# Optimization experiments

Hardware: AMD Instinct MI355X
Metric: run time of the kernel (lower is better)

## Reference

```python
import jax
import jax.numpy as jnp
from jax import lax
import numpy as np

D_MODEL = 4096
BATCH = 4
SEQ = 2048
DEPTH = 2

HEAD_DIM = 128
D_MIX = D_MODEL
D_RG = D_MIX // 4
D_NSA = D_MIX // 2
D_HG = D_MIX - D_RG - D_NSA

RG_BLOCKS = D_RG // HEAD_DIM
RG_CONV = 4
RG_C = 8.0

NSA_HEADS = D_NSA // HEAD_DIM
NSA_KV = 2
NSA_GROUP = NSA_HEADS // NSA_KV
CMP_LEN = 32
CMP_STRIDE = 16
CMP_HIDDEN = 256
SEL_LEN = 64
SEL_TOPN = 16
WINDOW = 512
Q_BLOCK = 64

HG_HEADS = D_HG // HEAD_DIM
HG_CHUNK = 64

ALPHA = (2.0 * DEPTH) ** 0.25
BETA = (8.0 * DEPTH) ** -0.25
ADA_SCALE = 0.1
LN_EPS = 1e-5
RMS_EPS = 1e-6
NEG_INF = -1e30
FORCE_SCORE = 1e9

KV_COLS = 2 * NSA_KV * HEAD_DIM
IN_SIZES = (D_RG, D_RG,
            D_NSA, KV_COLS, KV_COLS, KV_COLS, 3 * NSA_HEADS, D_NSA,
            D_HG, D_HG, D_HG, D_HG)
N_IN = sum(IN_SIZES)


def _layer_norm(x, g, b):
    xf = x.astype(jnp.float32)
    mu = jnp.mean(xf, axis=-1, keepdims=True)
    var = jnp.mean(jnp.square(xf - mu), axis=-1, keepdims=True)
    return ((xf - mu) * lax.rsqrt(var + LN_EPS)).astype(x.dtype) * g + b


def _masked_softmax(logits, valid):
    p = jax.nn.softmax(jnp.where(valid, logits, NEG_INF), axis=-1)
    return p * valid


def _alibi_slopes():
    h = np.arange(1, NSA_HEADS + 1, dtype=np.float32)
    s = np.power(np.float32(2.0), -8.0 * h / NSA_HEADS).astype(np.float32)
    return jnp.asarray(s.reshape(NSA_KV, NSA_GROUP))


def _causal_dwconv(x, w, b):
    T = x.shape[1]
    xp = jnp.pad(x, ((0, 0), (RG_CONV - 1, 0), (0, 0)))
    y = b
    for j in range(RG_CONV):
        y = y + xp[:, j:j + T] * w[j]
    return y


def _rg_lru(x, w_a, b_a, w_x, b_x, lam):
    B, T, _ = x.shape
    xb = x.reshape(B, T, RG_BLOCKS, HEAD_DIM)
    r = jax.nn.sigmoid(jnp.einsum('btnd,nde->btne', xb, w_a).reshape(B, T, D_RG) + b_a)
    i = jax.nn.sigmoid(jnp.einsum('btnd,nde->btne', xb, w_x).reshape(B, T, D_RG) + b_x)
    log_a = (-RG_C * jax.nn.softplus(-lam) * r).astype(jnp.float32)
    a = jnp.exp(log_a)
    mult = jnp.sqrt(-jnp.expm1(2.0 * log_a))
    mult = mult.at[:, 0].set(1.0)
    bx = mult * (i * x).astype(jnp.float32)

    def combine(left, right):
        a_l, b_l = left
        a_r, b_r = right
        return a_l * a_r, a_r * b_l + b_r

    _, h = lax.associative_scan(combine, (a, bx), axis=1)
    return h.astype(x.dtype)


def _nsa(q, kv_c, kv_s, kv_w, gate_logits, pe_k, pe_v, w1_k, w2_k, w1_v, w2_v):
    B, T, _ = q.shape
    dt = q.dtype
    f32 = jnp.float32
    G, R, D = NSA_KV, NSA_GROUP, HEAD_DIM
    scale = D ** -0.5
    slopes = _alibi_slopes()
    qh = q.reshape(B, T, G, R, D)

    def kv_split(kv):
        k, v = jnp.split(kv, 2, axis=-1)
        return k.reshape(B, T, G, D), v.reshape(B, T, G, D)

    kc, vc = kv_split(kv_c)
    ks, vs = kv_split(kv_s)
    kw, vw = kv_split(kv_w)
    t_pos = jnp.arange(T)

    n_cmp = (T - CMP_LEN) // CMP_STRIDE + 1
    cmp_idx = np.arange(n_cmp)[:, None] * CMP_STRIDE + np.arange(CMP_LEN)[None, :]

    def compress(k, pe, w1, w2):
        blk = k[:, cmp_idx] + pe[:, None, :]
        blk = blk.transpose(0, 1, 3, 2, 4).reshape(B, n_cmp, G, CMP_LEN * D)
        return jax.nn.silu(blk @ w1) @ w2

    k_cmp = compress(kc, pe_k, w1_k, w2_k)
    v_cmp = compress(vc, pe_v, w1_v, w2_v)
    cmp_end = jnp.asarray(cmp_idx[:, -1])
    d_cmp = (t_pos[:, None] - cmp_end[None, :]).astype(f32)
    lg_cmp = (jnp.einsum('btgrd,bjgd->bgrtj', qh, k_cmp).astype(f32) * scale
              - slopes[None, :, :, None, None] * d_cmp)
    p_cmp = _masked_softmax(lg_cmp, d_cmp >= 0)
    o_cmp = jnp.einsum('bgrtj,bjgd->btgrd', p_cmp.astype(dt), v_cmp)

    n_sel = T // SEL_LEN
    top_n = min(SEL_TOPN, n_sel)
    s_c = np.arange(n_cmp) * CMP_STRIDE
    s_s = np.arange(n_sel) * SEL_LEN
    overlap = np.clip(np.minimum(s_c[:, None] + CMP_LEN, s_s[None, :] + SEL_LEN)
                      - np.maximum(s_c[:, None], s_s[None, :]), 0, None).astype(np.float32) / CMP_LEN
    imp = jnp.einsum('bgrtj,jn->bgtn', p_cmp, jnp.asarray(overlap))
    n_ids = jnp.arange(n_sel)
    cur = t_pos // SEL_LEN
    future = jnp.asarray(s_s)[None, :] > t_pos[:, None]
    forced = (n_ids[None, :] == 0) | (n_ids[None, :] == cur[:, None]) | (n_ids[None, :] == cur[:, None] - 1)
    imp = jnp.where(future, NEG_INF, jnp.where(forced, FORCE_SCORE, imp))
    _, sel_idx = lax.top_k(imp, top_n)

    n_qb = T // Q_BLOCK
    q_blocks = qh.reshape(B, n_qb, Q_BLOCK, G, R, D).transpose(1, 0, 2, 3, 4, 5)
    idx_blocks = sel_idx.reshape(B, G, n_qb, Q_BLOCK, top_n).transpose(2, 0, 1, 3, 4)
    ks_blk = ks.reshape(B, n_sel, SEL_LEN, G, D).transpose(0, 3, 1, 2, 4)
    vs_blk = vs.reshape(B, n_sel, SEL_LEN, G, D).transpose(0, 3, 1, 2, 4)
    kw_pad = jnp.pad(kw, ((0, 0), (WINDOW, 0), (0, 0), (0, 0)))
    vw_pad = jnp.pad(vw, ((0, 0), (WINDOW, 0), (0, 0), (0, 0)))
    b_ix = jnp.arange(B)[:, None, None, None]
    g_ix = jnp.arange(G)[None, :, None, None]
    n_keys = top_n * SEL_LEN

    def block_fn(args):
        qb, idx, qb_i = args
        q0 = qb_i * Q_BLOCK
        tq = q0 + jnp.arange(Q_BLOCK)
        kg = ks_blk[b_ix, g_ix, idx]
        vg = vs_blk[b_ix, g_ix, idx]
        pos = idx[..., None] * SEL_LEN + jnp.arange(SEL_LEN)
        d_sel = (tq[None, None, :, None, None] - pos).reshape(B, G, 1, Q_BLOCK, n_keys).astype(f32)
        lg = jnp.einsum('bqgrd,bgqnld->bgrqnl', qb, kg).reshape(B, G, R, Q_BLOCK, n_keys).astype(f32) * scale
        p_sel = _masked_softmax(lg - slopes[None, :, :, None, None] * d_sel, d_sel >= 0)
        o_sel = jnp.einsum('bgrqk,bgqkd->bqgrd', p_sel.astype(dt), vg.reshape(B, G, Q_BLOCK, n_keys, D))
        kwin = lax.dynamic_slice_in_dim(kw_pad, q0, WINDOW + Q_BLOCK, axis=1)
        vwin = lax.dynamic_slice_in_dim(vw_pad, q0, WINDOW + Q_BLOCK, axis=1)
        kpos = q0 - WINDOW + jnp.arange(WINDOW + Q_BLOCK)
        d_win = tq[:, None] - kpos[None, :]
        valid = (d_win >= 0) & (d_win < WINDOW) & (kpos[None, :] >= 0)
        lw = (jnp.einsum('bqgrd,bkgd->bgrqk', qb, kwin).astype(f32) * scale
              - slopes[None, :, :, None, None] * d_win.astype(f32))
        p_win = _masked_softmax(lw, valid)
        o_win = jnp.einsum('bgrqk,bkgd->bqgrd', p_win.astype(dt), vwin)
        return o_sel, o_win

    o_sel, o_win = lax.map(block_fn, (q_blocks, idx_blocks, jnp.arange(n_qb)))
    o_sel = o_sel.transpose(1, 0, 2, 3, 4, 5).reshape(B, T, G, R, D)
    o_win = o_win.transpose(1, 0, 2, 3, 4, 5).reshape(B, T, G, R, D)

    g = jax.nn.sigmoid(gate_logits.reshape(B, T, G, R, 3))
    o = g[..., 0:1] * o_cmp + g[..., 1:2] * o_sel + g[..., 2:3] * o_win
    return o.reshape(B, T, D_NSA)


def _hgrn2(q, f_logit, v, out_gate, lb, norm_g):
    B, T, _ = q.shape
    dt = q.dtype
    f32 = jnp.float32
    n_ch = T // HG_CHUNK
    z = f_logit.astype(f32)
    lb = lb.astype(f32)
    log_f = jnp.logaddexp(jnp.log(lb), jnp.log1p(-lb) + jax.nn.log_sigmoid(z))
    k = (1.0 - lb) * jax.nn.sigmoid(-z)
    qs = jax.nn.silu(q.astype(f32))

    def chunks(a):
        return a.reshape(B, n_ch, HG_CHUNK, HG_HEADS, HEAD_DIM).transpose(1, 0, 2, 3, 4)

    qc, kc, vc, lfc = chunks(qs), chunks(k), chunks(v.astype(f32)), chunks(log_f)
    causal = jnp.tril(jnp.ones((HG_CHUNK, HG_CHUNK), dtype=bool))

    def step(S, inp):
        q_, k_, v_, lf = inp
        b = jnp.cumsum(lf, axis=1)
        b_last = b[:, -1]
        o_inter = jnp.einsum('bthk,bhkv->bthv', q_ * jnp.exp(b), S)
        diff = b[:, :, None] - b[:, None, :]
        decay = jnp.exp(jnp.where(causal[None, :, :, None, None], diff, -jnp.inf))
        A = jnp.einsum('bthk,btshk->bhts', q_, decay * k_[:, None])
        o_intra = jnp.einsum('bhts,bshv->bthv', A, v_)
        S = S * jnp.exp(b_last)[..., None] + jnp.einsum('bshk,bshv->bhkv', k_ * jnp.exp(b_last[:, None] - b), v_)
        return S, o_inter + o_intra

    S0 = jnp.zeros((B, HG_HEADS, HEAD_DIM, HEAD_DIM), f32)
    _, o = lax.scan(step, S0, (qc, kc, vc, lfc))
    o = o.transpose(1, 0, 2, 3, 4).reshape(B, T, HG_HEADS, HEAD_DIM)
    o = o * lax.rsqrt(jnp.mean(o * o, axis=-1, keepdims=True) + RMS_EPS) * norm_g.astype(f32)
    return (o.reshape(B, T, D_HG) * jax.nn.silu(out_gate.astype(f32))).astype(dt)


def setup_inputs(seed: int = 0) -> dict:
    key = jax.random.key(seed)
    ks = jax.random.split(key, 24)
    f32 = jnp.float32

    def nrm(k, shape, s):
        return jax.random.normal(k, shape, f32) * s

    a0 = jax.random.uniform(ks[11], (DEPTH, D_RG), f32, 0.9, 0.999) ** (1.0 / RG_C)
    return {
        "x": nrm(ks[0], (BATCH, SEQ, D_MODEL), 1.0),
        "c": nrm(ks[1], (BATCH, D_MODEL), 1.0),
        "w_ada": nrm(ks[2], (DEPTH, D_MODEL, 3 * D_MODEL), ADA_SCALE * D_MODEL ** -0.5),
        "b_ada": nrm(ks[3], (DEPTH, 3 * D_MODEL), 0.02),
        "w_in": nrm(ks[4], (DEPTH, D_MODEL, N_IN), D_MODEL ** -0.5),
        "rg_conv_w": nrm(ks[5], (DEPTH, RG_CONV, D_RG), RG_CONV ** -0.5),
        "rg_conv_b": nrm(ks[6], (DEPTH, D_RG), 0.02),
        "rg_w_a": nrm(ks[7], (DEPTH, RG_BLOCKS, HEAD_DIM, HEAD_DIM), HEAD_DIM ** -0.5),
        "rg_b_a": nrm(ks[8], (DEPTH, D_RG), 0.02),
        "rg_w_x": nrm(ks[9], (DEPTH, RG_BLOCKS, HEAD_DIM, HEAD_DIM), HEAD_DIM ** -0.5),
        "rg_b_x": nrm(ks[10], (DEPTH, D_RG), 0.02),
        "rg_lambda": jnp.log(a0) - jnp.log1p(-a0),
        "nsa_pe_k": nrm(ks[12], (DEPTH, CMP_LEN, HEAD_DIM), 0.1),
        "nsa_pe_v": nrm(ks[13], (DEPTH, CMP_LEN, HEAD_DIM), 0.1),
        "nsa_cmp_w1_k": nrm(ks[14], (DEPTH, CMP_LEN * HEAD_DIM, CMP_HIDDEN), (CMP_LEN * HEAD_DIM) ** -0.5),
# ... rest of the reference not shown
```

## Files before the change

kernel.hip:

```cpp
#include <hip/hip_runtime.h>
#include <cstdio>
#include <cstdint>
#define MK_SPLIT 0
#define PROBE_DUP -1
namespace pg8 {
#define PG8_LAS __attribute__((address_space(3)))
typedef unsigned short bf16_t;
typedef short bf16x8 __attribute__((ext_vector_type(8)));
typedef float f32x4 __attribute__((ext_vector_type(4)));
typedef unsigned u32x4 __attribute__((ext_vector_type(4)));
constexpr int BM = 256, BK = 64, HALF = 128, HTB = HALF * BK * 2  , STAGE_BYTES = 8 * HTB, NXCD = 8, WGM = 8;

__host__ __device__ __forceinline__ int lds_byte(int r, int c) { const int st = (r >> 4) * 2 + (c >> 5), rr = r & 15, cc = c & 31, ob = rr * 64 + cc * 2; return st * 1024 + (ob ^ (((ob >> 9) & 1) << 5)); }
__host__ __device__ __forceinline__ void stage_rc(int b, int& R, int& C) { const int st = b / 1024, sb = b % 1024, swz = sb ^ (((sb >> 9) & 1) << 5); R = (st >> 1) * 16 + swz / 64; C = (st & 1) * 32 + (swz % 64) / 2; }
__host__ __device__ __forceinline__ int perm32(int rho) { const int n = rho >> 4, i = rho & 15; return 8 * (i >> 2) + 4 * n + (i & 3); }

struct Unit { int pm, pn; };
struct Gemm { const bf16_t* A; const bf16_t* Bt; int M, N, K; };

struct StaticOrder {
    int nM, nN, nwg, G, c;
    __host__ __device__ void init(int M, int N, int G_, int c_) { nM = M / BM; nN = N / BM; nwg = nM * nN; G = G_; c = c_; }
    __host__ __device__ bool next(int i, Unit& u) const {
        const long L = (long)i * G + c; if (L >= nwg) return false;
// ... 187 lines not shown
constexpr size_t WS_U    = 266 * MiB;
constexpr size_t WS_P    = 330 * MiB;
constexpr size_t WS_XRES = 518 * MiB;
constexpr size_t WS_V    = 646 * MiB;
constexpr size_t WS_YCAT = 774 * MiB;
constexpr size_t WS_OACC = 838 * MiB;
constexpr size_t WS_HS   = 902 * MiB;
constexpr size_t WS_HDEC = 966 * MiB;
constexpr size_t WS_RGSA = 967 * MiB;
constexpr size_t WS_RGSH = 967 * MiB + 512 * 1024;
constexpr size_t WS_RGC  = 968 * MiB;
constexpr size_t WS_KCMP = 969 * MiB;
constexpr size_t WS_VCMP = 969 * MiB + 256 * 1024;
constexpr size_t WS_SEL  = 970 * MiB;
constexpr size_t WS_END  = 972 * MiB;

constexpr int CW_TMO = 0;
constexpr int CW_BAR = 4096;
constexpr int CW_Q = 8192;

constexpr int RING_BYTES = 131072;
constexpr int LDSCTL_OFF = 143360, MISC_OFF = LDSCTL_OFF + 320;
constexpr int LDS_BYTES = 147456;
constexpr int NWAVES = 8;

#define GAS __attribute__((address_space(1)))
#define LAS __attribute__((address_space(3)))
typedef unsigned short bf16;
typedef unsigned v4u __attribute__((ext_vector_type(4)));
typedef unsigned v2u __attribute__((ext_vector_type(2)));
typedef float f32x4 __attribute__((ext_vector_type(4)));
typedef float f32x16 __attribute__((ext_vector_type(16)));
typedef short bf16x8 __attribute__((ext_vector_type(8)));
typedef short s16x4 __attribute__((ext_vector_type(4)));
typedef GAS unsigned gu32;
#define RLX_AGENT __ATOMIC_RELAXED, __HIP_MEMORY_SCOPE_AGENT
#define LDS_WAIT() asm volatile("s_waitcnt lgkmcnt(0)" ::: "memory")
#define VM_WAIT() asm volatile("s_waitcnt vmcnt(0)" ::: "memory")
#define SBAR() __builtin_amdgcn_sched_barrier(0)
__device__ __forceinline__ unsigned f2bf(float f) { unsigned u = __builtin_bit_cast(unsigned, f); return (u + 0x7fffu + ((u >> 16) & 1u)) >> 16; }
__device__ __forceinline__ unsigned pk2(float lo, float hi) { return f2bf(lo) | (f2bf(hi) << 16); }
__device__ __forceinline__ float bf2f(unsigned h) { return __builtin_bit_cast(float, h << 16); }
__device__ __forceinline__ float bflo(unsigned w) { return __builtin_bit_cast(float, w << 16); }
__device__ __forceinline__ float bfhi(unsigned w) { return __builtin_bit_cast(float, w & 0xffff0000u); }
__device__ __forceinline__ float sigm(float x) { return 1.0f / (1.0f + __expf(-x)); }
__device__ __forceinline__ float silu(float x) { return x / (1.0f + __expf(-x)); }
__device__ __forceinline__ int crow(int r, int hi) { return (r & 3) + 8 * (r >> 2) + 4 * hi; }
__device__ __forceinline__ unsigned cvtpk(float lo, float hi) { unsigned r; asm volatile("v_cvt_pk_bf16_f32 %0, %1, %2" : "=v"(r) : "v"(lo), "v"(hi)); return r; }
__device__ __forceinline__ float wave_sum(float v) {
#pragma unroll
    for (int o = 1; o < 64; o <<= 1) v += __shfl_xor(v, o);
    return v;
}
#define XB_TMO      128
#define XB_XCNT(j)  (256  + 64 * (j))
#define XB_XSUB(j)  (1280 + 64 * (j))
#define XB_XGEN(j)  (2304 + 64 * (j))
#define XB_TOP      3328
#define XB_TOPGEN   3392
#define XCD_BAR_WORDS 3456
#define XB_SPIN_CAP (1u << 18)

__device__ __forceinline__ unsigned xb_ld(unsigned* p)              { return __hip_atomic_load(p, __ATOMIC_RELAXED, __HIP_MEMORY_SCOPE_AGENT); }
__device__ __forceinline__ unsigned xb_add(unsigned* p, unsigned v) { return __hip_atomic_fetch_add(p, v, __ATOMIC_RELAXED, __HIP_MEMORY_SCOPE_AGENT); }
__device__ __forceinline__ unsigned xb_xcc_id() { return (unsigned)__builtin_amdgcn_s_getreg((3 << 11) | 20) & 0xFu; }
#define XB_SPIN(cond, bar) do { unsigned _sp = 0; while (cond) { __builtin_amdgcn_s_sleep(1); \
    if ((++_sp & 255u) == 0u) { if (xb_ld(&(bar)[XB_TMO])) break; if (_sp > XB_SPIN_CAP) { atomicAdd(&(bar)[XB_TMO], 1u); break; } } } } while (0)

struct XcdBarrier {
    unsigned* bar; unsigned x;
    volatile LAS unsigned* st;
};

__device__ __forceinline__ XcdBarrier xcd_barrier_post(unsigned* bar, volatile LAS unsigned* st) {
    XcdBarrier b; b.bar = bar; b.x = xb_xcc_id(); b.st = st;
    if (threadIdx.x == 0) (void)xb_add(&bar[XB_XCNT(b.x)], 1u);
    return b;
}
__device__ __forceinline__ void xcd_barrier_complete(unsigned* bar, unsigned x, unsigned& nloc, unsigned& nx) {
    const unsigned G = gridDim.x * gridDim.y * gridDim.z;
    unsigned sum, cnt, mine, sp = 0u;
    for (;;) {
        sum = 0u; cnt = 0u; mine = 0u;
#pragma unroll
        for (unsigned j = 0; j < 16; ++j) { const unsigned c = xb_ld(&bar[XB_XCNT(j)]); sum += c; cnt += (c > 0u) ? 1u : 0u; mine = (j == x) ? c : mine; }
        if (sum == G) break;
        __builtin_amdgcn_s_sleep(1);
        if ((++sp & 255u) == 0u) { if (xb_ld(&bar[XB_TMO])) break; if (sp > XB_SPIN_CAP) { atomicAdd(&bar[XB_TMO], 1u); break; } }
    }
    nloc = mine > 0u ? mine : 1u; nx = cnt > 0u ? cnt : 1u;
}

__device__ __forceinline__ void xcd_barrier(const XcdBarrier& b) {
    asm volatile("s_waitcnt vmcnt(0)" ::: "memory");
    __syncthreads();
    if (threadIdx.x == 0) {
        unsigned* bar = b.bar;
        __builtin_amdgcn_s_waitcnt(0);
        unsigned nloc = b.st[0], nx = b.st[1];
        if (nloc == 0u) { xcd_barrier_complete(bar, b.x, nloc, nx); b.st[0] = nloc; b.st[1] = nx; }
        const unsigned old = xb_add(&bar[XB_XSUB(b.x)], 1u);
        const unsigned gen = old / nloc;
        if (old + 1u == (gen + 1u) * nloc) {
            __builtin_amdgcn_fence(__ATOMIC_RELEASE, "agent");
            asm volatile("s_waitcnt vmcnt(0)" ::: "memory");
            const unsigned og = xb_add(&bar[XB_TOP], 1u);
            const unsigned tg = og / nx;
            if (og + 1u == (tg + 1u) * nx) xb_add(&bar[XB_TOPGEN], 1u);
            else XB_SPIN(xb_ld(&bar[XB_TOPGEN]) == tg, bar);
            __builtin_amdgcn_fence(__ATOMIC_ACQUIRE, "agent");
            xb_add(&bar[XB_XGEN(b.x)], 1u);
            asm volatile("s_waitcnt vmcnt(0)" ::: "memory");
        } else {
            XB_SPIN(xb_ld(&bar[XB_XGEN(b.x)]) == gen, bar);
            __builtin_amdgcn_fence(__ATOMIC_ACQUIRE, "agent");
            asm volatile("s_waitcnt vmcnt(0)" ::: "memory");
        }
    }
    __syncthreads();
}

struct Frame {
    LAS unsigned char* lds;
    volatile LAS unsigned* MISC;
    gu32* ctl;
    int tid, lane, wave, vcu, G;
    unsigned char* ws; float* out;
    const float* const* in;
};
__device__ __forceinline__ bf16* ws_bf(const Frame& F, size_t off) { return (bf16*)(F.ws + off); }
__device__ __forceinline__ float* ws_f(const Frame& F, size_t off) { return (float*)(F.ws + off); }

__device__ __forceinline__ int launder_u(int v) { asm volatile("" : "+v"(v)); return __builtin_amdgcn_readfirstlane(v); }
template <class T> __device__ __forceinline__ T* launder_p(T* p) { const unsigned long long a = (unsigned long long)p;
    const unsigned lo = (unsigned)launder_u((int)(unsigned)a), hi = (unsigned)launder_u((int)(unsigned)(a >> 32)); return (T*)(((unsigned long long)hi << 32) | lo); }
__device__ __forceinline__ void launder(Frame& F) {
    F.ws = launder_p(F.ws); F.out = launder_p(F.out); F.ctl = (gu32*)launder_p((unsigned*)F.ctl);
    F.G = launder_u(F.G); F.vcu = launder_u(F.vcu);
    { const unsigned lb = (unsigned)launder_u((int)(unsigned)(uintptr_t)F.lds); F.lds = (LAS unsigned char*)(uintptr_t)lb; F.MISC = (volatile LAS unsigned*)(F.lds + MISC_OFF); }
    { int t = threadIdx.x; asm volatile("" : "+v"(t)); F.tid = t; F.lane = t & 63; F.wave = __builtin_amdgcn_readfirstlane(t >> 6); }
}

__device__ __forceinline__ int q_next(Frame& F, int qid) {
    __syncthreads();
    if (F.tid == 0) F.MISC[0] = __hip_atomic_fetch_add(F.ctl + CW_Q + 64 * qid, 1u, RLX_AGENT);
    __syncthreads();
    return (int)F.MISC[0];
}

__device__ __forceinline__ int win_src_col(int np) { return np < 5632 ? np : (np < 11776 ? np + 48 : (np < 11824 ? np - 11776 + 5632 : -1)); }
template <int MODE>
__device__ __forceinline__ void transpose_item(const float* W, int K, int N, bf16* WT, LAS float* scr, int kb, int nb, int lane) {
    const int k0 = 64 * kb, n0 = 64 * nb, rr = lane >> 4, cq = lane & 15;
    int nsrc = n0 + 4 * cq; if (MODE == 1) nsrc = win_src_col(nsrc);
    const float* src = W + (size_t)(k0 + rr) * N + (nsrc >= 0 ? nsrc : 0);
    f32x4 v[16];
#pragma unroll
    for (int i = 0; i < 16; ++i) v[i] = (nsrc >= 0) ? *(const GAS f32x4*)(src + (size_t)(4 * i) * N) : (f32x4){0.f, 0.f, 0.f, 0.f};
#pragma unroll
    for (int i = 0; i < 16; ++i) { LAS float* d = scr + (4 * i + rr) * 65 + 4 * cq; d[0] = v[i][0]; d[1] = v[i][1]; d[2] = v[i][2]; d[3] = v[i][3]; }
    LDS_WAIT(); asm volatile("" ::: "memory");
    const int c = lane & 7;
#pragma unroll
    for (int j = 0; j < 8; ++j) { const int n = (lane >> 3) + 8 * j; const LAS float* s = scr + (8 * c) * 65 + n;
        v4u o; o.x = pk2(s[0 * 65], s[1 * 65]); o.y = pk2(s[2 * 65], s[3 * 65]); o.z = pk2(s[4 * 65], s[5 * 65]); o.w = pk2(s[6 * 65], s[7 * 65]);
        *(GAS v4u*)(WT + (size_t)(n0 + n) * K + k0 + 8 * c) = o; }
    LDS_WAIT(); asm volatile("" ::: "memory");
// ... 391 lines not shown
        for (int ks = 0; ks < 8; ++ks) { const bf16x8 a = *(const LAS bf16x8*)(hbf + arow * 264 + 32 * ks + 8 * kq);
            const bf16x8 bb = *(const GAS bf16x8*)(W2T + (size_t)(16 * F.wave + arow) * 256 + 32 * ks + 8 * kq); a2 = mfma16(a, bb, a2); }
        bf16* CMP = ws_bf(F, kv ? WS_VCMP : WS_KCMP);
#pragma unroll
        for (int rg = 0; rg < 4; ++rg) { const int rho2 = rt * 16 + 4 * kq + rg;
            if (rho2 < 1016) { const int b2 = rho2 / 254, rem2 = rho2 - b2 * 254, j2 = rem2 >> 1, g2 = rem2 & 1;
                CMP[((size_t)(b2 * 2 + g2) * 128 + j2) * 128 + 16 * F.wave + arow] = (bf16)f2bf(a2[rg]); } }
    }
    __syncthreads();
}

#define KSWZ(row, colB) ((row) * 256 + ((colB) ^ (((row) & 7) << 4)))
__device__ __forceinline__ int v_st(int k, int c) { const int kk = (k & ~0xC) | ((k & 4) << 1) | ((k & 8) >> 1); return ((kk >> 3) * 4 + (c >> 5)) * 512 + ((kk & 7) * 32 + (c & 31)) * 2; }
__device__ __forceinline__ int v_rd_base(int lane) { return ((lane & 3) << 3) | (((lane >> 2) & 3) << 6) | (((lane >> 4) & 1) << 5) | (((lane >> 5) & 1) << 8); }
constexpr int v_rd_off(int d0, int ks, int half) { return d0 * 512 + ks * 4096 + half * 2048; }
template <int OFF> __device__ __forceinline__ s16x4 tr_read(int vb) {
    s16x4 r; asm volatile("ds_read_b64_tr_b16 %0, %1 offset:%2" : "=&v"(r) : "v"(vb), "i"(OFF) : "memory"); return r;
}
template <int D0> __device__ __forceinline__ void pv_one(f32x16& od, int vb, bf16x8 pa0, bf16x8 pa1, bf16x8 pa2, bf16x8 pa3) {
    const s16x4 l0 = tr_read<v_rd_off(D0, 0, 0)>(vb), h0 = tr_read<v_rd_off(D0, 0, 1)>(vb), l1 = tr_read<v_rd_off(D0, 1, 0)>(vb), h1 = tr_read<v_rd_off(D0, 1, 1)>(vb);
    const s16x4 l2 = tr_read<v_rd_off(D0, 2, 0)>(vb), h2 = tr_read<v_rd_off(D0, 2, 1)>(vb), l3 = tr_read<v_rd_off(D0, 3, 0)>(vb), h3 = tr_read<v_rd_off(D0, 3, 1)>(vb);
    asm volatile("s_waitcnt lgkmcnt(0)" ::: "memory"); SBAR();
#define PK(L, H) (bf16x8){L[0], L[1], L[2], L[3], H[0], H[1], H[2], H[3]}
    od = mfma32(pa0, PK(l0, h0), od);
    od = mfma32(pa1, PK(l1, h1), od);
    od = mfma32(pa2, PK(l2, h2), od);
    od = mfma32(pa3, PK(l3, h3), od);
#undef PK
}
__device__ __forceinline__ void pv_d0(f32x16* o, int vb, bf16x8 pa0, bf16x8 pa1, bf16x8 pa2, bf16x8 pa3) {
    pv_one<0>(o[0], vb, pa0, pa1, pa2, pa3); pv_one<1>(o[1], vb, pa0, pa1, pa2, pa3); pv_one<2>(o[2], vb, pa0, pa1, pa2, pa3); pv_one<3>(o[3], vb, pa0, pa1, pa2, pa3);
}
__device__ __forceinline__ void qkt(f32x16& p0, f32x16& p1, const LAS char* Ks, const bf16x8* qr, int r32, int hi) {
    p0 = f32x16{}; p1 = f32x16{};
#pragma unroll
    for (int d0 = 0; d0 < 8; ++d0) { const int cb = (d0 * 16 + hi * 8) * 2;
        const bf16x8 b0 = *(const LAS bf16x8*)(Ks + KSWZ(r32, cb));
        const bf16x8 b1 = *(const LAS bf16x8*)(Ks + KSWZ(32 + r32, cb));
        p0 = mfma32(b0, qr[d0], p0);
        p1 = mfma32(b1, qr[d0], p1); }
}
__device__ __forceinline__ void p_to_frag(const f32x16& p0, const f32x16& p1, bf16x8& pa0, bf16x8& pa1, bf16x8& pa2, bf16x8& pa3) {
#define PK4(P, BASE, OUT) do { unsigned a0 = cvtpk(P[BASE + 0], P[BASE + 1]), a1 = cvtpk(P[BASE + 2], P[BASE + 3]);   \
    unsigned b0 = cvtpk(P[BASE + 4], P[BASE + 5]), b1 = cvtpk(P[BASE + 6], P[BASE + 7]);                              \
    auto r0 = __builtin_amdgcn_permlane32_swap(a0, b0, false, false); auto r1 = __builtin_amdgcn_permlane32_swap(a1, b1, false, false); \
    v4u w = {r0[0], r1[0], r0[1], r1[1]}; OUT = as_bf16x8(w); } while (0)
    PK4(p0, 0, pa0); PK4(p0, 8, pa1); PK4(p1, 0, pa2); PK4(p1, 8, pa3);
#undef PK4
}
__device__ __forceinline__ float half_swap_max(float v) { auto rr = __builtin_amdgcn_permlane32_swap(__float_as_uint(v), __float_as_uint(v), false, false); return fmaxf(__uint_as_float(rr[0]), __uint_as_float(rr[1])); }
__device__ __forceinline__ float half_swap_sum(float v) { auto rr = __builtin_amdgcn_permlane32_swap(__float_as_uint(v), __float_as_uint(v), false, false); return __uint_as_float(rr[0]) + __uint_as_float(rr[1]); }

struct KVRegs { v4u k0, k1, v0, v1; };
__device__ __forceinline__ void kv_load(KVRegs& R, const bf16* Kg, const bf16* Vg, size_t ld, int sr, int sc) {
    R.k0 = *(const GAS v4u*)(Kg + (size_t)sr * ld + sc); R.k1 = *(const GAS v4u*)(Kg + (size_t)(32 + sr) * ld + sc);
    R.v0 = *(const GAS v4u*)(Vg + (size_t)sr * ld + sc); R.v1 = *(const GAS v4u*)(Vg + (size_t)(32 + sr) * ld + sc);
}
__device__ __forceinline__ void kv_write(const KVRegs& R, LAS char* Kl, LAS char* Vl, int sr, int sc) {
    *(LAS v4u*)(Kl + KSWZ(sr, sc * 2)) = R.k0; *(LAS v4u*)(Kl + KSWZ(32 + sr, sc * 2)) = R.k1;
    *(LAS v4u*)(Vl + v_st(sr, sc)) = R.v0; *(LAS v4u*)(Vl + v_st(32 + sr, sc)) = R.v1;
}
constexpr int koff(int r) { return (r & 3) + 8 * (r >> 2); }
template <int MODE>
__device__ __forceinline__ void sm_tile(f32x16& p0, f32x16& p1, int dist0, bool rowsel, float C1, float C2, float& m, float& l, float& alpha) {
    float pmax = -1e30f;
#pragma unroll
    for (int r = 0; r < 16; ++r) { const int d = dist0 - koff(r); const bool ok = (MODE == 0) ? (rowsel && d >= 0) : (d >= 0 && d < WINDOW);
        const float lg = ok ? fmaf(p0[r], C1, -C2 * (float)d) : -1e30f; p0[r] = lg; pmax = fmaxf(pmax, lg); }
#pragma unroll
    for (int r = 0; r < 16; ++r) { const int d = dist0 - 32 - koff(r); const bool ok = (MODE == 0) ? (rowsel && d >= 0) : (d >= 0 && d < WINDOW);
        const float lg = ok ? fmaf(p1[r], C1, -C2 * (float)d) : -1e30f; p1[r] = lg; pmax = fmaxf(pmax, lg); }
    pmax = half_swap_max(pmax);
    const float mn = fmaxf(m, pmax);
    alpha = __builtin_amdgcn_exp2f(m - mn);
    const float mref = (mn < -1e29f) ? 0.f : mn;
    float ps = 0.f;
#pragma unroll
    for (int r = 0; r < 16; ++r) { p0[r] = __builtin_amdgcn_exp2f(p0[r] - mref); ps += p0[r]; }
#pragma unroll
    for (int r = 0; r < 16; ++r) { p1[r] = __builtin_amdgcn_exp2f(p1[r] - mref); ps += p1[r]; }
    ps = half_swap_sum(ps);
    l = l * alpha + ps; m = mn;
}
__device__ __forceinline__ void o_rescale(f32x16* o, float a, LAS float* al_l, int r32, int hi) {
    if (__any(a < 1.0f)) { if (hi == 0) al_l[r32] = a; LDS_WAIT();
#pragma unroll
        for (int r = 0; r < 16; ++r) { const float s = al_l[crow(r, hi)];
#pragma unroll
            for (int d = 0; d < 4; ++d) o[d][r] *= s; }
        LDS_WAIT(); }
}
__device__ __forceinline__ void row_bcast16(float v, float* out16, LAS float* li_l, int r32, int hi) {
    if (hi == 0) li_l[r32] = v; LDS_WAIT();
#pragma unroll
    for (int r = 0; r < 16; ++r) out16[r] = li_l[crow(r, hi)];
    LDS_WAIT();
}

__device__ __forceinline__ void nsa_cmp_item(Frame& F, int l, int item) {
    const int qb = item & 31, g = (item >> 5) & 1, b = item >> 6, q0 = 64 * qb;
    const int ntile = (4 * qb + 3) > 64 ? 2 : 1;
    LAS char* Kl = (LAS char*)F.lds; LAS char* Vl = Kl + 32768;
    LAS float* wsf = (LAS float*)(F.lds + 65536) + F.wave * 64;
    LAS float* impP = (LAS float*)(F.lds + 67584);
    const bf16* P = ws_bf(F, WS_P);
    const int r32 = F.lane & 31, hi = F.lane >> 5;
    {   const int sr = F.tid >> 4, sc = (F.tid & 15) * 8;
        const bf16* KC = ws_bf(F, WS_KCMP) + (size_t)(b * 2 + g) * 128 * 128; const bf16* VC = ws_bf(F, WS_VCMP) + (size_t)(b * 2 + g) * 128 * 128;
        for (int tl = 0; tl < ntile; ++tl) { KVRegs R; kv_load(R, KC + tl * 64 * 128, VC + tl * 64 * 128, 128, sr, sc); kv_write(R, Kl + tl * 16384, Vl + tl * 16384, sr, sc); } }
    __syncthreads();
    const int hg = g * 8 + F.wave;
    const float slope = exp2f(-0.5f * (float)(hg + 1));
    const int vb0 = (int)(uintptr_t)Vl + v_rd_base(F.lane);
    float* OACC = ws_f(F, WS_OACC);
    for (int qh = 0; qh < 2; ++qh) {
        const int t = q0 + 32 * qh + r32; const size_t row = (size_t)b * SEQ + t;
        bf16x8 qr[8];
#pragma unroll
        for (int d0 = 0; d0 < 8; ++d0) qr[d0] = *(const GAS bf16x8*)(P + row * NPAD + PC_Q + hg * 128 + 16 * d0 + 8 * hi);
        f32x16 p0, p1, p2, p3;
        qkt(p0, p1, Kl, qr, r32, hi);
        if (ntile == 2) qkt(p2, p3, Kl + 16384, qr, r32, hi); else { p2 = f32x16{}; p3 = f32x16{}; }
        const int base0 = t - 31 - 64 * hi; float mx = -1e30f;
#define LG(Pv, SH) _Pragma("unroll") for (int r = 0; r < 16; ++r) { const int d = base0 - (SH) - 16 * koff(r); const float lg = (d >= 0) ? (Pv[r] * SM_SCALE - slope * (float)d) : -1e30f; Pv[r] = lg; mx = fmaxf(mx, lg); }
        LG(p0, 0) LG(p1, 512) LG(p2, 1024) LG(p3, 1536)
#undef LG
        mx = half_swap_max(mx);
        const float mref = (mx < -1e29f) ? 0.f : mx; float sum = 0.f;
#define EX(Pv) _Pragma("unroll") for (int r = 0; r < 16; ++r) { Pv[r] = __expf(Pv[r] - mref); sum += Pv[r]; }
        EX(p0) EX(p1) EX(p2) EX(p3)
#undef EX
        sum = half_swap_sum(sum);
        const float inv = sum > 0.f ? 1.0f / sum : 0.f;
#define SC(Pv, S) _Pragma("unroll") for (int r = 0; r < 16; ++r) Pv[r] *= (S);
        SC(p0, inv) SC(p1, inv) SC(p2, inv) SC(p3, inv)
        {   float cg[16], sp[16];
#define GRP(Pv, GB) _Pragma("unroll") for (int i = 0; i < 4; ++i) { sp[(GB) + i] = 0.5f * Pv[4 * i + 3]; cg[(GB) + i] = (Pv[4 * i] + Pv[4 * i + 1]) + (Pv[4 * i + 2] + sp[(GB) + i]); }
            GRP(p0, 0) GRP(p1, 4) GRP(p2, 8) GRP(p3, 12)
#undef GRP
            float oth[16];
#pragma unroll
            for (int G = 0; G < 16; ++G) oth[G] = __shfl_xor(sp[G], 32);
#pragma unroll
            for (int G = 0; G < 16; ++G) { float v = cg[G]; if (hi) v += oth[G]; else if (G > 0) v += oth[G - 1];
                impP[(F.wave * 64 + 32 * qh + r32) * 32 + 2 * G + hi] = v; }
        }
        const float g0 = sigm(bf2f(P[row * NPAD + PC_GL + hg * 3 + 0]));
        SC(p0, g0) SC(p1, g0) SC(p2, g0) SC(p3, g0)
#undef SC
        f32x16 o[4] = {};
        { bf16x8 pa0, pa1, pa2, pa3; p_to_frag(p0, p1, pa0, pa1, pa2, pa3); pv_d0(o, vb0, pa0, pa1, pa2, pa3); }
        if (ntile == 2) { bf16x8 pa0, pa1, pa2, pa3; p_to_frag(p2, p3, pa0, pa1, pa2, pa3); pv_d0(o, vb0 + 16384, pa0, pa1, pa2, pa3); }
#pragma unroll
        for (int r = 0; r < 16; ++r) { const size_t orow = (size_t)b * SEQ + q0 + 32 * qh + crow(r, hi);
#pragma unroll
            for (int d0 = 0; d0 < 4; ++d0) OACC[orow * D_NSA + hg * 128 + 32 * d0 + r32] = o[d0][r]; }
    }
    __syncthreads();
    LAS float* impS = (LAS float*)F.lds;
    const int q = F.tid >> 3, sub = F.tid & 7;
#pragma unroll
    for (int e = 0; e < 4; ++e) { const int n = 4 * sub + e; float s = 0.f;
#pragma unroll
        for (int w = 0; w < 8; ++w) s += impP[(w * 64 + q) * 32 + n];
        if (n > qb) s = -1e30f; else if (n == 0 || n == qb || n == qb - 1) s = 1e9f;
        impS[q * 33 + n] = s; }
    __syncthreads();
    {   float mine[4]; int rank[4];
#pragma unroll
        for (int e = 0; e < 4; ++e) { mine[e] = impS[q * 33 + 4 * sub + e]; rank[e] = 0; }
        for (int mI = 0; mI < 32; ++mI) { const float sm = impS[q * 33 + mI];
#pragma unroll
            for (int e = 0; e < 4; ++e) rank[e] += (sm > mine[e] || (sm == mine[e] && mI < 4 * sub + e)) ? 1 : 0; }
        unsigned bits = 0u;
#pragma unroll
        for (int e = 0; e < 4; ++e) if (rank[e] < TOPN && (4 * sub + e) <= qb) bits |= 1u << (4 * sub + e);
        bits |= __shfl_xor(bits, 1); bits |= __shfl_xor(bits, 2); bits |= __shfl_xor(bits, 4);
        if (sub == 0) ((unsigned*)(F.ws + WS_SEL))[(size_t)(b * 2 + g) * SEQ + q0 + q] = bits;
    }
    __syncthreads();
}

template <int MODE>
__device__ __forceinline__ void attn_branch(Frame& F, f32x16* o, float& lsum, const bf16x8* qr, const bf16* Kg, const bf16* Vg, unsigned tiles, unsigned mymask,
                                            int t, float C1, float C2, LAS char* Kl, LAS char* Vl, LAS float* wsf, int vb0) {
    const int r32 = F.lane & 31, hi = F.lane >> 5, sr = F.tid >> 4, sc = (F.tid & 15) * 8;
    float m = -1e30f; lsum = 0.f;
    unsigned rem = tiles;
    KVRegs R;
    { const int n = __builtin_ctz(rem); kv_load(R, Kg + (size_t)(64 * n) * NPAD, Vg + (size_t)(64 * n) * NPAD, NPAD, sr, sc); }
    while (rem) {
        const int n = __builtin_ctz(rem); rem &= rem - 1u;
        __syncthreads();
        kv_write(R, Kl, Vl, sr, sc);
        __syncthreads();
        if (rem) { const int n2 = __builtin_ctz(rem); kv_load(R, Kg + (size_t)(64 * n2) * NPAD, Vg + (size_t)(64 * n2) * NPAD, NPAD, sr, sc); }
        f32x16 p0, p1; qkt(p0, p1, Kl, qr, r32, hi);
        float alpha;
        int dist0 = t - 64 * n - 4 * hi; asm volatile("" : "+v"(dist0));
        sm_tile<MODE>(p0, p1, dist0, ((mymask >> n) & 1u) != 0u, C1, C2, m, lsum, alpha);
        o_rescale(o, alpha, wsf, r32, hi);
        bf16x8 pa0, pa1, pa2, pa3; p_to_frag(p0, p1, pa0, pa1, pa2, pa3);
        pv_d0(o, vb0, pa0, pa1, pa2, pa3);
    }
}
__device__ __forceinline__ void nsa_attn_item(Frame& F, int l, int item) {
    const int qb = 31 - (item >> 4), rest = item & 15, b = rest >> 2, g = (rest >> 1) & 1, hh = rest & 1, q0 = 64 * qb;
    const int r32 = F.lane & 31, hi = F.lane >> 5;
    const int hg = 8 * g + 4 * hh + (F.wave >> 1), qh = F.wave & 1, t = q0 + 32 * qh + r32;
    const size_t row = (size_t)b * SEQ + t;
    const float slope = exp2f(-0.5f * (float)(hg + 1)), C1 = SM_SCALE * LOG2E, C2 = slope * LOG2E;
    LAS char* Kl = (LAS char*)F.lds; LAS char* Vl = Kl + 16384; LAS float* wsf = (LAS float*)(F.lds + 32768) + F.wave * 64;
    const int vb0 = (int)(uintptr_t)Vl + v_rd_base(F.lane);
    const bf16* P = ws_bf(F, WS_P);
    bf16x8 qr[8];
#pragma unroll
    for (int d0 = 0; d0 < 8; ++d0) qr[d0] = *(const GAS bf16x8*)(P + row * NPAD + PC_Q + hg * 128 + 16 * d0 + 8 * hi);
    const unsigned* SEL = (const unsigned*)(F.ws + WS_SEL) + (size_t)(b * 2 + g) * SEQ;
    const unsigned mymask = SEL[t];
    unsigned uni = SEL[q0 + F.lane];
#pragma unroll
    for (int o_ = 1; o_ < 64; o_ <<= 1) uni |= __shfl_xor(uni, o_);
    uni = __builtin_amdgcn_readfirstlane(uni);
    const unsigned upto = (qb == 31) ? 0xffffffffu : ((2u << qb) - 1u);
    const float* OACC = ws_f(F, WS_OACC);
    LAS unsigned* stash = (LAS unsigned*)(F.lds + 36864) + F.tid;
    float lsum, rs[16];
    {
        f32x16 o[4] = {};
        attn_branch<0>(F, o, lsum, qr, P + (size_t)b * SEQ * NPAD + PC_KVS + g * 128, P + (size_t)b * SEQ * NPAD + PC_KVS + 256 + g * 128, uni & upto, mymask, t, C1, C2, Kl, Vl, wsf, vb0);
        const float g1 = sigm(bf2f(P[row * NPAD + PC_GL + hg * 3 + 1]));
        row_bcast16(g1 / lsum, rs, wsf + 32, r32, hi);
#pragma unroll
        for (int d0 = 0; d0 < 4; ++d0)
#pragma unroll
            for (int r = 0; r < 16; r += 2) stash[(d0 * 8 + (r >> 1)) * 512] = cvtpk(o[d0][r] * rs[r], o[d0][r + 1] * rs[r + 1]);
    }
    {
        f32x16 o[4] = {};
        const int nlo = qb > 8 ? qb - 8 : 0;
        const unsigned wt = upto & ~((1u << nlo) - 1u);
        attn_branch<1>(F, o, lsum, qr, P + (size_t)b * SEQ * NPAD + PC_KVW + g * 128, P + (size_t)b * SEQ * NPAD + PC_KVW + 256 + g * 128, wt, 0xffffffffu, t, C1, C2, Kl, Vl, wsf, vb0);
        const float g2 = sigm(bf2f(P[row * NPAD + PC_GL + hg * 3 + 2]));
        row_bcast16(g2 / lsum, rs, wsf + 32, r32, hi);
        const size_t rb = (size_t)b * SEQ + q0 + 32 * qh + 4 * hi;
        const float* oa = OACC + rb * D_NSA + hg * 128 + r32;
        const bf16* gp = P + rb * NPAD + PC_NSAG + hg * 128 + r32;
        bf16* yp = ws_bf(F, WS_YCAT) + rb * DM + 1024 + hg * 128 + r32;
#pragma unroll
        for (int r = 0; r < 16; ++r) {
#pragma unroll
            for (int d0 = 0; d0 < 4; ++d0) { const unsigned sw = stash[(d0 * 8 + (r >> 1)) * 512];
                const float sel = (r & 1) ? bfhi(sw) : bflo(sw);
                const float v = oa[(size_t)koff(r) * D_NSA + 32 * d0] + sel + o[d0][r] * rs[r];
                const float gt = silu(bf2f(gp[(size_t)koff(r) * NPAD + 32 * d0]));
                yp[(size_t)koff(r) * DM + 32 * d0] = (bf16)f2bf(v * gt); }
            asm volatile("" ::: "memory");
        }
    }
    __syncthreads();
}

#ifndef PROBE_DUP
#define PROBE_DUP -1
#endif
#ifndef MK_SPLIT
#define MK_SPLIT 0
#endif
constexpr int N_PHASES = 2 + 6 * DEPTH;
struct Args { const float* in[23]; float* out; unsigned char* ws; int ph_lo, ph_hi; };
__global__ void __launch_bounds__(NWAVES * 64, 2) hymba_fwd(Args args) {
    extern __shared__ __attribute__((aligned(16))) unsigned char lds[];
    Frame F;
    F.lds = (LAS unsigned char*)lds;
    F.MISC = (volatile LAS unsigned*)(F.lds + MISC_OFF);
    F.tid = threadIdx.x; F.lane = F.tid & 63; F.wave = __builtin_amdgcn_readfirstlane(F.tid >> 6);
    F.G = gridDim.x; { const int bx = blockIdx.x; F.vcu = (F.G % 8 == 0) ? (bx % 8) * (F.G / 8) + bx / 8 : bx; }
    F.ws = args.ws; F.out = args.out; F.ctl = (gu32*)(args.ws + WS_CTL);
    F.in = args.in;
    for (int u = F.tid; u < (LDS_BYTES - LDSCTL_OFF) / 4; u += NWAVES * 64) ((LAS unsigned*)(F.lds + LDSCTL_OFF))[u] = 0u;
    __syncthreads();
#if MK_SPLIT
#define GRID_BAR() do { } while (0)
#else
    XcdBarrier bar = xcd_barrier_post((unsigned*)(F.ctl + CW_BAR), F.MISC + 8);
#define GRID_BAR() xcd_barrier(bar)
#endif
#if MK_SPLIT
    const int lo = args.ph_lo, hi_ = args.ph_hi;
#define IN(k) (lo <= (k) && (k) < hi_)
#define BOTH(k) (IN(k) && IN((k) + 1))
#else
#define IN(k) true
#define BOTH(k) ((k) + 1 < N_PHASES)
#endif

    if (IN(0)) { launder(F); p0_prologue(F);
#if PROBE_DUP == 0
            launder(F); __syncthreads(); p0_prologue(F);
#endif
        if (BOTH(0)) GRID_BAR(); }
    if (IN(1)) { launder(F); p1_u0(F); if (BOTH(1)) GRID_BAR(); }
    for (int l = 0; l < DEPTH; ++l) {
        const int pb = 2 + 6 * l;
        if (IN(pb + 0)) { launder(F);
            pg8::Gemm g{ws_bf(F, WS_U), ws_bf(F, WS_WIN) + (size_t)l * NPAD * DM, MROWS, NPAD, DM}; pg8::StaticOrder S; S.init(MROWS, NPAD, F.G, (int)blockIdx.x);
            pg8::EpiBf16 E{ws_bf(F, WS_P), NPAD};
            pg8::gemm_phase<pg8::EpiBf16, pg8::StaticOrder, true, true>(F.lds, g, S, E);
#if PROBE_DUP == 1
            launder(F); __syncthreads(); pg8::gemm_phase<pg8::EpiBf16, pg8::StaticOrder, true, true>(F.lds, g, S, E);
#endif
            if (BOTH(pb + 0)) GRID_BAR();
        }
        if (IN(pb + 1)) { launder(F);
            for (int it = F.vcu; it < 128; it += F.G) cmp_item(F, l, it);
            launder(F);
            for (int it = F.vcu; it < 1024; it += F.G) hg1_item(F, l, it);
            launder(F);
            for (int it = F.vcu; it < 1024; it += F.G) rg_item<1>(F, l, it);
#if PROBE_DUP == 2
            launder(F); for (int it = F.vcu; it < 128; it += F.G) cmp_item(F, l, it); launder(F); for (int it = F.vcu; it < 1024; it += F.G) hg1_item(F, l, it); launder(F); for (int it = F.vcu; it < 1024; it += F.G) rg_item<1>(F, l, it);
#endif
            if (BOTH(pb + 1)) GRID_BAR();
        }
        if (IN(pb + 2)) { launder(F);
// ... 74 lines not shown
```

Baseline: 3.816 ms.

## Double-buffer NSA attention KV tiles and skip masking on interior tiles

The NSA selected and sliding-window attention loop now keeps two KV buffers in LDS. The next tile is written into the idle buffer while the current one is consumed, which removes one of the two barriers per iteration and overlaps the LDS writes with compute. Tiles that are fully unmasked (not the diagonal or the window-edge tile) use a cheaper softmax path that folds the ALiBi bias into one fma and skips the per-element validity checks. Tiles are now processed from highest to lowest index, LDS use doubles and the stash and scratch offsets move, and the barrier poll loop is no longer unrolled.

```diff
diff --git a/kernel.hip b/kernel.hip
--- a/kernel.hip
+++ b/kernel.hip
@@ -293,7 +293,7 @@
     unsigned sum, cnt, mine, sp = 0u;
     for (;;) {
         sum = 0u; cnt = 0u; mine = 0u;
-#pragma unroll
+#pragma unroll 1
         for (unsigned j = 0; j < 16; ++j) { const unsigned c = xb_ld(&bar[XB_XCNT(j)]); sum += c; cnt += (c > 0u) ? 1u : 0u; mine = (j == x) ? c : mine; }
         if (sum == G) break;
         __builtin_amdgcn_s_sleep(1);
@@ -851,6 +851,24 @@
     ps = half_swap_sum(ps);
     l = l * alpha + ps; m = mn;
 }
+__device__ __forceinline__ void sm_tile_fast(f32x16& p0, f32x16& p1, float base, float C1, float C2, float& m, float& l, float& alpha) {
+    float pmax = -1e30f;
+#pragma unroll
+    for (int r = 0; r < 16; ++r) { const float lg = fmaf(p0[r], C1, fmaf((float)koff(r), C2, base)); p0[r] = lg; pmax = fmaxf(pmax, lg); }
+#pragma unroll
+    for (int r = 0; r < 16; ++r) { const float lg = fmaf(p1[r], C1, fmaf((float)(koff(r) + 32), C2, base)); p1[r] = lg; pmax = fmaxf(pmax, lg); }
+    pmax = half_swap_max(pmax);
+    const float mn = fmaxf(m, pmax);
+    alpha = __builtin_amdgcn_exp2f(m - mn);
+    const float mref = (mn < -1e29f) ? 0.f : mn;
+    float ps = 0.f;
+#pragma unroll
+    for (int r = 0; r < 16; ++r) { p0[r] = __builtin_amdgcn_exp2f(p0[r] - mref); ps += p0[r]; }
+#pragma unroll
+    for (int r = 0; r < 16; ++r) { p1[r] = __builtin_amdgcn_exp2f(p1[r] - mref); ps += p1[r]; }
+    ps = half_swap_sum(ps);
+    l = l * alpha + ps; m = mn;
+}
 __device__ __forceinline__ void o_rescale(f32x16* o, float a, LAS float* al_l, int r32, int hi) {
     if (__any(a < 1.0f)) { if (hi == 0) al_l[r32] = a; LDS_WAIT();
 #pragma unroll
@@ -952,25 +970,32 @@
 
 template <int MODE>
 __device__ __forceinline__ void attn_branch(Frame& F, f32x16* o, float& lsum, const bf16x8* qr, const bf16* Kg, const bf16* Vg, unsigned tiles, unsigned mymask,
-                                            int t, float C1, float C2, LAS char* Kl, LAS char* Vl, LAS float* wsf, int vb0) {
+                                            int t, int qb, float C1, float C2, LAS char* KV, LAS float* wsf) {
     const int r32 = F.lane & 31, hi = F.lane >> 5, sr = F.tid >> 4, sc = (F.tid & 15) * 8;
     float m = -1e30f; lsum = 0.f;
-    unsigned rem = tiles;
+    unsigned rem = tiles; int cur = 0;
     KVRegs R;
-    { const int n = __builtin_ctz(rem); kv_load(R, Kg + (size_t)(64 * n) * NPAD, Vg + (size_t)(64 * n) * NPAD, NPAD, sr, sc); }
+    { const int n = 31 - __builtin_clz(rem); kv_load(R, Kg + (size_t)(64 * n) * NPAD, Vg + (size_t)(64 * n) * NPAD, NPAD, sr, sc); }
+    __syncthreads();
+    kv_write(R, KV, KV + 16384, sr, sc);
+    __syncthreads();
     while (rem) {
-        const int n = __builtin_ctz(rem); rem &= rem - 1u;
-        __syncthreads();
-        kv_write(R, Kl, Vl, sr, sc);
-        __syncthreads();
-        if (rem) { const int n2 = __builtin_ctz(rem); kv_load(R, Kg + (size_t)(64 * n2) * NPAD, Vg + (size_t)(64 * n2) * NPAD, NPAD, sr, sc); }
+        const int n = 31 - __builtin_clz(rem); rem &= ~(1u << n);
+        LAS char* Kl = KV + cur * 32768; LAS char* Vl = Kl + 16384;
+        if (rem) { const int n2 = 31 - __builtin_clz(rem); kv_load(R, Kg + (size_t)(64 * n2) * NPAD, Vg + (size_t)(64 * n2) * NPAD, NPAD, sr, sc); }
         f32x16 p0, p1; qkt(p0, p1, Kl, qr, r32, hi);
         float alpha;
         int dist0 = t - 64 * n - 4 * hi; asm volatile("" : "+v"(dist0));
-        sm_tile<MODE>(p0, p1, dist0, ((mymask >> n) & 1u) != 0u, C1, C2, m, lsum, alpha);
+        const bool rowsel = ((mymask >> n) & 1u) != 0u;
+        const bool masked = (n == qb) || (MODE == 1 && n == qb - 8);
+        if (masked) sm_tile<MODE>(p0, p1, dist0, rowsel, C1, C2, m, lsum, alpha);
+        else sm_tile_fast(p0, p1, rowsel ? -C2 * (float)dist0 : -1e30f, C1, C2, m, lsum, alpha);
         o_rescale(o, alpha, wsf, r32, hi);
         bf16x8 pa0, pa1, pa2, pa3; p_to_frag(p0, p1, pa0, pa1, pa2, pa3);
-        pv_d0(o, vb0, pa0, pa1, pa2, pa3);
+        pv_d0(o, (int)(uintptr_t)Vl + v_rd_base(F.lane), pa0, pa1, pa2, pa3);
+        if (rem) kv_write(R, KV + (cur ^ 1) * 32768, KV + (cur ^ 1) * 32768 + 16384, sr, sc);
+        __syncthreads();
+        cur ^= 1;
     }
 }
 __device__ __forceinline__ void nsa_attn_item(Frame& F, int l, int item) {
@@ -979,8 +1004,7 @@
     const int hg = 8 * g + 4 * hh + (F.wave >> 1), qh = F.wave & 1, t = q0 + 32 * qh + r32;
     const size_t row = (size_t)b * SEQ + t;
     const float slope = exp2f(-0.5f * (float)(hg + 1)), C1 = SM_SCALE * LOG2E, C2 = slope * LOG2E;
-    LAS char* Kl = (LAS char*)F.lds; LAS char* Vl = Kl + 16384; LAS float* wsf = (LAS float*)(F.lds + 32768) + F.wave * 64;
-    const int vb0 = (int)(uintptr_t)Vl + v_rd_base(F.lane);
+    LAS char* KV = (LAS char*)F.lds; LAS float* wsf = (LAS float*)(F.lds + 65536) + F.wave * 64;
     const bf16* P = ws_bf(F, WS_P);
     bf16x8 qr[8];
 #pragma unroll
@@ -993,11 +1017,11 @@
     uni = __builtin_amdgcn_readfirstlane(uni);
     const unsigned upto = (qb == 31) ? 0xffffffffu : ((2u << qb) - 1u);
     const float* OACC = ws_f(F, WS_OACC);
-    LAS unsigned* stash = (LAS unsigned*)(F.lds + 36864) + F.tid;
+    LAS unsigned* stash = (LAS unsigned*)(F.lds + 67584) + F.tid;
     float lsum, rs[16];
     {
         f32x16 o[4] = {};
-        attn_branch<0>(F, o, lsum, qr, P + (size_t)b * SEQ * NPAD + PC_KVS + g * 128, P + (size_t)b * SEQ * NPAD + PC_KVS + 256 + g * 128, uni & upto, mymask, t, C1, C2, Kl, Vl, wsf, vb0);
+        attn_branch<0>(F, o, lsum, qr, P + (size_t)b * SEQ * NPAD + PC_KVS + g * 128, P + (size_t)b * SEQ * NPAD + PC_KVS + 256 + g * 128, uni & upto, mymask, t, qb, C1, C2, KV, wsf);
         const float g1 = sigm(bf2f(P[row * NPAD + PC_GL + hg * 3 + 1]));
         row_bcast16(g1 / lsum, rs, wsf + 32, r32, hi);
 #pragma unroll
@@ -1009,7 +1033,7 @@
         f32x16 o[4] = {};
         const int nlo = qb > 8 ? qb - 8 : 0;
         const unsigned wt = upto & ~((1u << nlo) - 1u);
-        attn_branch<1>(F, o, lsum, qr, P + (size_t)b * SEQ * NPAD + PC_KVW + g * 128, P + (size_t)b * SEQ * NPAD + PC_KVW + 256 + g * 128, wt, 0xffffffffu, t, C1, C2, Kl, Vl, wsf, vb0);
+        attn_branch<1>(F, o, lsum, qr, P + (size_t)b * SEQ * NPAD + PC_KVW + g * 128, P + (size_t)b * SEQ * NPAD + PC_KVW + 256 + g * 128, wt, 0xffffffffu, t, qb, C1, C2, KV, wsf);
         const float g2 = sigm(bf2f(P[row * NPAD + PC_GL + hg * 3 + 2]));
         row_bcast16(g2 / lsum, rs, wsf + 32, r32, hi);
         const size_t rb = (size_t)b * SEQ + q0 + 32 * qh + 4 * hi;
```

Result: no change. 3.758 ms (-1.5%).
